# Kernel optimization log

Measured on AMD Instinct MI355X. Metric: run time of the kernel, lower is better.

The kernel has to match this reference:

```python
"""Two consecutive layers of a hybrid post-norm (DeepNorm) decoder trunk.

Each layer has two sub-layers:
  1. Token mixing: a single combined input projection of the normalised residual stream
     whose columns are partitioned into (a) an RWKV-7 time-mixing group (8 heads x 64,
     generalized delta-rule state with data-dependent decay and vector-valued in-context
     learning rate), (b) a DeepSeek-V3-style multi-head latent attention group (8 heads,
     low-rank q and kv latents, decoupled shared rotary key), and (c) two per-channel
     sigmoid gates (one per branch). Each branch is projected to D_MODEL, the branches are
     merged as sigmoid(g_rwkv)*y_rwkv + sigmoid(g_mla)*y_mla, then one output projection.
  2. Channel mixing: gated MLP with a causal depthwise convolution (width 3) between the
     up-projection and the SiLU gate.
Both sub-layers use x <- LayerNorm(alpha*x + f(x)), alpha = (2*DEPTH)**0.25.
16 learned meta tokens are prepended before the first layer and dropped from the output.

Inputs:  x (BATCH, SEQ, D_MODEL) float32, meta tokens (16, D_MODEL), per-layer weights
         stacked along a leading DEPTH axis.
Output:  (BATCH, SEQ, D_MODEL)
"""
import jax, jax.numpy as jnp
from jax import lax
import numpy as np

D_MODEL = 1024
BATCH = 16
SEQ = 4096
DEPTH = 2

N_META = 16

HEAD_DIM = 64
RWKV_HEADS = 8
RWKV_WIDTH = RWKV_HEADS * HEAD_DIM
DECAY_LORA = 64
ICLR_LORA = 64
GATE_LORA = 160
GN_EPS = 64e-5

MLA_HEADS = 8
QK_NOPE_DIM = 64
QK_ROPE_DIM = 32
V_HEAD_DIM = 64
Q_LORA_RANK = 256
KV_LORA_RANK = 256
ROPE_THETA = 10000.0
ATTN_BLOCK = 128
MLA_WIDTH = MLA_HEADS * V_HEAD_DIM

D_FF = 2816
CONV_WIDTH = 3

N_BRANCHES = 2
RWKV_COLS = 3 * RWKV_WIDTH + DECAY_LORA + ICLR_LORA + GATE_LORA
MLA_COLS = Q_LORA_RANK + KV_LORA_RANK + QK_ROPE_DIM
GATE_COLS = N_BRANCHES * D_MODEL
IN_COLS = RWKV_COLS + MLA_COLS + GATE_COLS

DEEPNORM_ALPHA = float((2 * DEPTH) ** 0.25)
DEEPNORM_BETA = float((8 * DEPTH) ** -0.25)
LN_EPS = 1e-5
RMS_EPS = 1e-6


def _layer_norm(x, g, b):
    xf = x.astype(jnp.float32)
    mu = jnp.mean(xf, axis=-1, keepdims=True)
    var = jnp.mean(jnp.square(xf - mu), axis=-1, keepdims=True)
    return ((xf - mu) * lax.rsqrt(var + LN_EPS) * g + b).astype(x.dtype)


def _rms_norm(x, g):
    xf = x.astype(jnp.float32)
    return (xf * lax.rsqrt(jnp.mean(jnp.square(xf), axis=-1, keepdims=True) + RMS_EPS) * g).astype(x.dtype)


def _shift(x, n):
    return jnp.pad(x, ((0, 0), (n, 0), (0, 0)))[:, : x.shape[1]]


def _rope(x, pos):
    half = x.shape[-1] // 2
    inv_freq = ROPE_THETA ** (-jnp.arange(half, dtype=jnp.float32) / half)
    ang = pos.astype(jnp.float32)[:, None] * inv_freq[None, :]
    cos = jnp.cos(ang)[None, :, None, :]
    sin = jnp.sin(ang)[None, :, None, :]
    x1 = x[..., :half].astype(jnp.float32)
    x2 = x[..., half:].astype(jnp.float32)
    return jnp.concatenate([x1 * cos - x2 * sin, x1 * sin + x2 * cos], axis=-1).astype(x.dtype)


def _wkv7_scan(r, decay, k, v, kk, a):
    B, T, H, N = r.shape

    def step(S, inp):
        r_t, w_t, k_t, v_t, kk_t, a_t = inp
        s_kk = jnp.einsum('bhvk,bhk->bhv', S, kk_t)
        S = (S * w_t[:, :, None, :]
             - s_kk[..., :, None] * (kk_t * a_t)[:, :, None, :]
             + v_t[..., :, None] * k_t[:, :, None, :])
        y_t = jnp.einsum('bhvk,bhk->bhv', S, r_t)
        return S, y_t

    xs = tuple(jnp.moveaxis(t, 1, 0) for t in (r, decay, k, v, kk, a))
    S0 = jnp.zeros((B, H, N, N), dtype=r.dtype)
    _, y = lax.scan(step, S0, xs)
    return jnp.moveaxis(y, 0, 1)


def _rwkv7_mix(p, mu, w0, w_lora_up, a0, a_lora_up, g_lora_up, k_k, k_a, r_k, lnx_g, lnx_b):
    B, T, _ = p.shape
    p = p + (_shift(p, 1) - p) * mu
    splits = np.cumsum([RWKV_WIDTH, RWKV_WIDTH, RWKV_WIDTH, DECAY_LORA, ICLR_LORA]).tolist()
    r, k, v, wd, ad, gd = jnp.split(p, splits, axis=-1)
    w_raw = -jax.nn.softplus(-(w0 + jnp.tanh(wd) @ w_lora_up)) - 0.5
    decay = jnp.exp(-jnp.exp(w_raw.astype(jnp.float32))).astype(p.dtype)
    a = jax.nn.sigmoid(a0 + ad @ a_lora_up)
    g = jax.nn.sigmoid(gd) @ g_lora_up

    def heads(t):
        return t.reshape(B, T, RWKV_HEADS, HEAD_DIM)

    kk = heads(k * k_k).astype(jnp.float32)
    kk = (kk / jnp.maximum(jnp.sqrt(jnp.sum(kk * kk, axis=-1, keepdims=True)), 1e-12)).astype(p.dtype)
    k = k * (1.0 + (a - 1.0) * k_a)
    r_h, k_h, v_h, a_h, w_h = heads(r), heads(k), heads(v), heads(a), heads(decay)
    y = _wkv7_scan(r_h, w_h, k_h, v_h, kk, a_h)
    yf = y.astype(jnp.float32)
    ym = jnp.mean(yf, axis=-1, keepdims=True)
    yv = jnp.mean(jnp.square(yf - ym), axis=-1, keepdims=True)
    yn = ((yf - ym) * lax.rsqrt(yv + GN_EPS)).reshape(B, T, RWKV_WIDTH) * lnx_g + lnx_b
    yn = yn.astype(p.dtype)
    bonus = (jnp.sum(r_h * k_h * r_k, axis=-1, keepdims=True) * v_h).reshape(B, T, RWKV_WIDTH)
    return (yn + bonus) * g


def _causal_attention(q, k, v):
    T = q.shape[1]
    scale = 1.0 / float(np.sqrt(q.shape[-1]))
    bounds = [(0, N_META)] + [(s, min(s + ATTN_BLOCK, T)) for s in range(N_META, T, ATTN_BLOCK)]
    outs = []
    for s, e in bounds:
        sc = jnp.einsum('bqhd,bkhd->bhqk', q[:, s:e], k[:, :e],
                        preferred_element_type=jnp.float32) * scale
        causal = jnp.arange(e)[None, :] <= jnp.arange(s, e)[:, None]
        sc = jnp.where(causal[None, None], sc, -jnp.inf)
        probs = jax.nn.softmax(sc, axis=-1).astype(v.dtype)
        outs.append(jnp.einsum('bhqk,bkhd->bqhd', probs, v[:, :e]))
    return jnp.concatenate(outs, axis=1)


def _mla(p, pos, q_norm_g, w_uq, kv_norm_g, w_uk, w_uv):
    B, T, _ = p.shape
    cq, ckv, kr = jnp.split(p, [Q_LORA_RANK, Q_LORA_RANK + KV_LORA_RANK], axis=-1)
    q = (_rms_norm(cq, q_norm_g) @ w_uq).reshape(B, T, MLA_HEADS, QK_NOPE_DIM + QK_ROPE_DIM)
    q = jnp.concatenate([q[..., :QK_NOPE_DIM], _rope(q[..., QK_NOPE_DIM:], pos)], axis=-1)
    ckv = _rms_norm(ckv, kv_norm_g)
    k_nope = (ckv @ w_uk).reshape(B, T, MLA_HEADS, QK_NOPE_DIM)
    v = (ckv @ w_uv).reshape(B, T, MLA_HEADS, V_HEAD_DIM)
    k_rope = _rope(kr[:, :, None, :], pos)
    k = jnp.concatenate([k_nope, jnp.broadcast_to(k_rope, (B, T, MLA_HEADS, QK_ROPE_DIM))], axis=-1)
    return _causal_attention(q, k, v).reshape(B, T, MLA_WIDTH)


def _conv_ffn(x, w_up, conv_w, conv_b, w_down):
    u = x @ w_up
    u = sum(conv_w[CONV_WIDTH - 1 - j] * _shift(u, j) for j in range(CONV_WIDTH)) + conv_b
    gate, val = jnp.split(u, 2, axis=-1)
    return (jax.nn.silu(gate) * val) @ w_down


def setup_inputs(seed: int = 0) -> dict:
    key = jax.random.key(seed)
    ks = iter(list(jax.random.split(key, 48)))
    L = DEPTH
    beta = DEEPNORM_BETA

    def nrm(shape, scale):
        return scale * jax.random.normal(next(ks), shape, jnp.float32)

    def gain(shape):
        return 1.0 + nrm(shape, 0.02)

    def unif(shape, lo, hi):
        return jax.random.uniform(next(ks), shape, jnp.float32, lo, hi)

    return {
        'x': nrm((BATCH, SEQ, D_MODEL), 1.0),
        'meta_tokens': nrm((N_META, D_MODEL), 1.0),
        'ln_in_g': gain((D_MODEL,)),
        'ln_in_b': nrm((D_MODEL,), 0.02),
        'w_in': nrm((L, D_MODEL, IN_COLS), D_MODEL ** -0.5),
        'mu_shift': unif((L, RWKV_COLS), 0.0, 1.0),
        'w0': unif((L, RWKV_WIDTH), -5.0, 1.0),
        'w_lora_up': nrm((L, DECAY_LORA, RWKV_WIDTH), 0.1),
        'a0': nrm((L, RWKV_WIDTH), 0.5),
        'a_lora_up': nrm((L, ICLR_LORA, RWKV_WIDTH), 0.1),
        'g_lora_up': nrm((L, GATE_LORA, RWKV_WIDTH), GATE_LORA ** -0.5),
        'k_k': 0.85 + nrm((L, RWKV_WIDTH), 0.02),
        'k_a': gain((L, RWKV_WIDTH)),
        'r_k': nrm((L, RWKV_HEADS, HEAD_DIM), 0.1),
        'lnx_g': gain((L, RWKV_WIDTH)),
        'lnx_b': nrm((L, RWKV_WIDTH), 0.02),
        'q_norm_g': gain((L, Q_LORA_RANK)),
        'w_uq': nrm((L, Q_LORA_RANK, MLA_HEADS * (QK_NOPE_DIM + QK_ROPE_DIM)), Q_LORA_RANK ** -0.5),
        'kv_norm_g': gain((L, KV_LORA_RANK)),
        'w_uk': nrm((L, KV_LORA_RANK, MLA_HEADS * QK_NOPE_DIM), KV_LORA_RANK ** -0.5),
        'w_uv': nrm((L, KV_LORA_RANK, MLA_HEADS * V_HEAD_DIM), KV_LORA_RANK ** -0.5),
        'w_proj_rwkv': nrm((L, RWKV_WIDTH, D_MODEL), beta * RWKV_WIDTH ** -0.5),
        'w_proj_mla': nrm((L, MLA_WIDTH, D_MODEL), beta * MLA_WIDTH ** -0.5),
        'w_out': nrm((L, D_MODEL, D_MODEL), beta * D_MODEL ** -0.5),
        'ln1_g': gain((L, D_MODEL)),
        'ln1_b': nrm((L, D_MODEL), 0.02),
        'w_up': nrm((L, D_MODEL, 2 * D_FF), D_MODEL ** -0.5),
        'conv_w': nrm((L, CONV_WIDTH, 2 * D_FF), CONV_WIDTH ** -0.5),
        'conv_b': nrm((L, 2 * D_FF), 0.02),
        'w_down': nrm((L, D_FF, D_MODEL), beta * D_FF ** -0.5),
        'ln2_g': gain((L, D_MODEL)),
        'ln2_b': nrm((L, D_MODEL), 0.02),
    }


def reference(x, meta_tokens, ln_in_g, ln_in_b, w_in, mu_shift, w0, w_lora_up, a0, a_lora_up,
              g_lora_up, k_k, k_a, r_k, lnx_g, lnx_b, q_norm_g, w_uq, kv_norm_g, w_uk, w_uv,
              w_proj_rwkv, w_proj_mla, w_out, ln1_g, ln1_b, w_up, conv_w, conv_b, w_down,
              ln2_g, ln2_b):
    B = x.shape[0]
    meta = jnp.broadcast_to(meta_tokens[None].astype(x.dtype), (B, N_META, D_MODEL))
    h = jnp.concatenate([meta, x], axis=1)
    T = h.shape[1]
    pos = jnp.arange(T, dtype=jnp.int32)
    h = _layer_norm(h, ln_in_g, ln_in_b)
    for l in range(DEPTH):
        p = h @ w_in[l]
        p_rwkv, p_mla, p_gate = jnp.split(p, [RWKV_COLS, RWKV_COLS + MLA_COLS], axis=-1)
        y_rwkv = _rwkv7_mix(p_rwkv, mu_shift[l], w0[l], w_lora_up[l], a0[l], a_lora_up[l],
                            g_lora_up[l], k_k[l], k_a[l], r_k[l], lnx_g[l], lnx_b[l])
        y_mla = _mla(p_mla, pos, q_norm_g[l], w_uq[l], kv_norm_g[l], w_uk[l], w_uv[l])
        gate_rwkv, gate_mla = jnp.split(jax.nn.sigmoid(p_gate), N_BRANCHES, axis=-1)
        mixed = gate_rwkv * (y_rwkv @ w_proj_rwkv[l]) + gate_mla * (y_mla @ w_proj_mla[l])
        h = _layer_norm(DEEPNORM_ALPHA * h + mixed @ w_out[l], ln1_g[l], ln1_b[l])
        f = _conv_ffn(h, w_up[l], conv_w[l], conv_b[l], w_down[l])
        h = _layer_norm(DEEPNORM_ALPHA * h + f, ln2_g[l], ln2_b[l])
    return h[:, N_META:]
```

## Files before the change

kernel.hip:

```cpp
#include <hip/hip_runtime.h>
#include <hip/hip_cooperative_groups.h>
#include <cstdio>
#include <cstring>
namespace cg = cooperative_groups;

#ifndef PHMASK
#define PHMASK 0xFFFF
#endif
#ifndef PROBE_HOT
#define PROBE_HOT 0
#endif
#ifndef PROBE_FI
#define PROBE_FI 0
#endif
#ifndef REPMASK
#define REPMASK 0
#endif
typedef unsigned short u16;
using bf16x8 = __attribute__((ext_vector_type(8))) short;
using f32x4 = __attribute__((ext_vector_type(4))) float;

constexpr int B_ = 16, SEQ_ = 4096, NMETA_ = 16, T_ = 4112, M_ = B_ * T_, D_ = 1024;
constexpr int PC_ = 2368;
constexpr int PMLA_ = 1824, PKV_ = 2080, PKR_ = 2336;
// ... 426 lines not shown
  }
  const float ma = wave_sum(sa, lane) * (1.0f / 1024.0f), mb = wave_sum(sb, lane) * (1.0f / 1024.0f);
  float qa = 0.f, qb = 0.f;
#pragma unroll
  for (int i = 0; i < 4; i++) {
    va[i].x -= ma; va[i].y -= ma; va[i].z -= ma; va[i].w -= ma;
    vb[i].x -= mb; vb[i].y -= mb; vb[i].z -= mb; vb[i].w -= mb;
    qa += va[i].x * va[i].x + va[i].y * va[i].y + va[i].z * va[i].z + va[i].w * va[i].w;
    qb += vb[i].x * vb[i].x + vb[i].y * vb[i].y + vb[i].z * vb[i].z + vb[i].w * vb[i].w;
  }
  const float ra = rsqrtf(wave_sum(qa, lane) * (1.0f / 1024.0f) + 1e-5f), rb = rsqrtf(wave_sum(qb, lane) * (1.0f / 1024.0f) + 1e-5f);
#pragma unroll
  for (int i = 0; i < 4; i++) {
    float4 gg = *(const float4*)(g + i * 256 + lane * 4);
    float4 bb = *(const float4*)(b + i * 256 + lane * 4);
    float4 oa, ob;
    oa.x = va[i].x * ra * gg.x + bb.x; oa.y = va[i].y * ra * gg.y + bb.y; oa.z = va[i].z * ra * gg.z + bb.z; oa.w = va[i].w * ra * gg.w + bb.w;
    ob.x = vb[i].x * rb * gg.x + bb.x; ob.y = vb[i].y * rb * gg.y + bb.y; ob.z = vb[i].z * rb * gg.z + bb.z; ob.w = vb[i].w * rb * gg.w + bb.w;
    *(float4*)(dstA + i * 256 + lane * 4) = oa;
    *(float4*)(dstB + i * 256 + lane * 4) = ob;
    if (dbA) {
      *(uint2*)(dbA + i * 256 + lane * 4) = make_uint2(pk2(oa.x, oa.y), pk2(oa.z, oa.w));
      *(uint2*)(dbB + i * 256 + lane * 4) = make_uint2(pk2(ob.x, ob.y), pk2(ob.z, ob.w));
    }
  }
}

struct ScanIn {
  float kk[16][64], wr[16][64], w[16][64], kt[16][64], kka[16][64], v[16][64], g[16][64];
  float c[16][4];
};
struct ScanRaw { uint2 r, k, v, rp, kp, vp, a, g; float4 dec; };

__device__ __forceinline__ ScanRaw scan_fetch(const u16* __restrict__ P, const float* __restrict__ DEC,
                                              const u16* __restrict__ AA, const u16* __restrict__ GG, int rowbase, int t,
                                              int hc) {
  ScanRaw w;
  size_t row = (size_t)(rowbase + t);
  const u16* pp = P + row * PC_ + hc;
  w.r = *(const uint2*)(pp);
  w.k = *(const uint2*)(pp + 512);
  w.v = *(const uint2*)(pp + 1024);
  if (t > 0) {
    w.rp = *(const uint2*)(pp - PC_);
    w.kp = *(const uint2*)(pp - PC_ + 512);
    w.vp = *(const uint2*)(pp - PC_ + 1024);
  } else {
    w.rp = make_uint2(0, 0); w.kp = make_uint2(0, 0); w.vp = make_uint2(0, 0);
  }
  w.dec = *(const float4*)(DEC + row * 512 + hc);
  w.a = *(const uint2*)(AA + row * 512 + hc);
  w.g = *(const uint2*)(GG + row * 512 + hc);
  return w;
}

__device__ __forceinline__ void unpack4(uint2 u, float (&o)[4]) {
  o[0] = bflo(u.x); o[1] = bfhi(u.x); o[2] = bflo(u.y); o[3] = bfhi(u.y);
}

__device__ __forceinline__ void scan_unit(const Params& p, int l, int bh, char* smem, const int tid) {
  const int lane = tid & 63, wave = tid >> 6;
  const int b = bh >> 3, h = bh & 7;
  const int rowbase = b * T_;
  const u16* P = (const u16*)(p.ws + OFF_P);
  const float* DEC = (const float*)(p.ws + OFF_DEC);
  const u16* AA = (const u16*)(p.ws + OFF_AA);
  const u16* GG = (const u16*)(p.ws + OFF_GG);
  u16* YR = (u16*)(p.ws + OFF_AA);
  ScanIn* in = (ScanIn*)smem;
  float(*ybuf)[64] = (float(*)[64])(smem + 2 * sizeof(ScanIn));
  const int tl = tid >> 4, kq = tid & 15, hc = h * 64 + kq * 4;
  float(*cst)[64] = (float(*)[64])(smem + 2 * sizeof(ScanIn) + 16 * 64 * 4);
  if (tid < 64) {
    const float* mu = p.in[5] + (size_t)l * 1824;
    const int ch = h * 64 + tid;
    cst[0][tid] = mu[ch];
    cst[1][tid] = mu[512 + ch];
    cst[2][tid] = mu[1024 + ch];
    cst[3][tid] = p.in[11][l * 512 + ch];
    float ka_ = p.in[12][l * 512 + ch];
    cst[4][tid] = ka_;
    cst[5][tid] = 1.0f - ka_;
    cst[6][tid] = p.in[13][l * 512 + ch];
    cst[7][tid] = p.in[14][l * 512 + ch];
    cst[8][tid] = p.in[15][l * 512 + ch];
  }
  __syncthreads();
  const int rp = lane >> 3, ks = lane & 7, row0 = wave * 16 + rp * 2;
  typedef float f2s __attribute__((ext_vector_type(2)));
  f2s S2[2][4];
#pragma unroll
  for (int i = 0; i < 2; i++)
#pragma unroll
    for (int e = 0; e < 4; e++) S2[i][e] = f2s{0.f, 0.f};

  auto stage = [&](const ScanRaw& w, ScanIn& dst) {
    float r[4], k[4], v[4], rq[4], kp[4], vp[4], a[4], g[4];
    unpack4(w.r, r); unpack4(w.k, k); unpack4(w.v, v);
    unpack4(w.rp, rq); unpack4(w.kp, kp); unpack4(w.vp, vp);
    unpack4(w.a, a); unpack4(w.g, g);
    float dec[4] = {w.dec.x, w.dec.y, w.dec.z, w.dec.w};
    float mu_r[4], mu_k[4], mu_v[4], kkw[4], kaw[4], omk[4], rkw[4];
    *(float4*)mu_r = *(const float4*)&cst[0][kq * 4]; *(float4*)mu_k = *(const float4*)&cst[1][kq * 4];
    *(float4*)mu_v = *(const float4*)&cst[2][kq * 4]; *(float4*)kkw = *(const float4*)&cst[3][kq * 4];
    *(float4*)kaw = *(const float4*)&cst[4][kq * 4]; *(float4*)omk = *(const float4*)&cst[5][kq * 4];
    *(float4*)rkw = *(const float4*)&cst[6][kq * 4];
    float kkr[4], ss = 0.f;
#pragma unroll
    for (int e = 0; e < 4; e++) {
      r[e] = r[e] + (rq[e] - r[e]) * mu_r[e];
      k[e] = k[e] + (kp[e] - k[e]) * mu_k[e];
      v[e] = v[e] + (vp[e] - v[e]) * mu_v[e];
      kkr[e] = k[e] * kkw[e];
      ss += kkr[e] * kkr[e];
    }
    ss = sum16(ss);
    float inv = 1.0f / fmaxf(sqrtf(ss), 1e-12f);
    float c1 = 0.f, c2 = 0.f, c3 = 0.f;
    float kk[4], ktl[4], kka[4], wr[4];
#pragma unroll
    for (int e = 0; e < 4; e++) {
      kk[e] = kkr[e] * inv;
      ktl[e] = k[e] * fmaf(a[e], kaw[e], omk[e]);
      kka[e] = kk[e] * a[e];
      wr[e] = dec[e] * r[e];
      c1 += kka[e] * r[e];
      c2 += ktl[e] * r[e];
      c3 += r[e] * ktl[e] * rkw[e];
    }
    c1 = sum16(c1); c2 = sum16(c2); c3 = sum16(c3);
    *(float4*)&dst.kk[tl][kq * 4] = make_float4(kk[0], kk[1], kk[2], kk[3]);
    *(float4*)&dst.wr[tl][kq * 4] = make_float4(wr[0], wr[1], wr[2], wr[3]);
    *(float4*)&dst.w[tl][kq * 4] = make_float4(dec[0], dec[1], dec[2], dec[3]);
    *(float4*)&dst.kt[tl][kq * 4] = make_float4(ktl[0], ktl[1], ktl[2], ktl[3]);
    *(float4*)&dst.kka[tl][kq * 4] = make_float4(kka[0], kka[1], kka[2], kka[3]);
    *(float4*)&dst.v[tl][kq * 4] = make_float4(v[0], v[1], v[2], v[3]);
    *(float4*)&dst.g[tl][kq * 4] = make_float4(g[0], g[1], g[2], g[3]);
    if (kq == 0) *(float4*)&dst.c[tl][0] = make_float4(c1, c2, c3, 0.f);
  };

  {
    ScanRaw w0 = scan_fetch(P, DEC, AA, GG, rowbase, tl, hc);
    stage(w0, in[0]);
  }
  __syncthreads();
  constexpr int NCH = T_ / 16;
  for (int c = 0; c < NCH; c++) {
    ScanIn& cur = in[c & 1];
    ScanRaw nx;
    const bool have_next = (c + 1 < NCH);
    if (have_next) nx = scan_fetch(P, DEC, AA, GG, rowbase, (c + 1) * 16 + tl, hc);
    {
      typedef float f2 __attribute__((ext_vector_type(2)));
      struct StepIn { float4 kk0, kk1, wr0, wr1, w0, w1, kt0, kt1, ka0, ka1; float2 vv, cc; };
      auto ldstep = [&](int s) {
        StepIn r;
        r.kk0 = *(const float4*)&cur.kk[s][ks * 8]; r.kk1 = *(const float4*)&cur.kk[s][ks * 8 + 4];
        r.wr0 = *(const float4*)&cur.wr[s][ks * 8]; r.wr1 = *(const float4*)&cur.wr[s][ks * 8 + 4];
        r.w0 = *(const float4*)&cur.w[s][ks * 8];   r.w1 = *(const float4*)&cur.w[s][ks * 8 + 4];
        r.kt0 = *(const float4*)&cur.kt[s][ks * 8]; r.kt1 = *(const float4*)&cur.kt[s][ks * 8 + 4];
        r.ka0 = *(const float4*)&cur.kka[s][ks * 8]; r.ka1 = *(const float4*)&cur.kka[s][ks * 8 + 4];
        r.vv = *(const float2*)&cur.v[s][row0];
        r.cc = *(const float2*)&cur.c[s][0];
        return r;
      };
#pragma unroll 1
      for (int s4 = 0; s4 < 16; s4 += 4) {
      float yv[4][2];
#pragma unroll
      for (int u = 0; u < 4; u++) {
        const int s = s4 + u;
        const StepIn in_ = ldstep(s);
        const f2 kk[4] = {{in_.kk0.x, in_.kk0.y}, {in_.kk0.z, in_.kk0.w}, {in_.kk1.x, in_.kk1.y}, {in_.kk1.z, in_.kk1.w}};
        const f2 wr[4] = {{in_.wr0.x, in_.wr0.y}, {in_.wr0.z, in_.wr0.w}, {in_.wr1.x, in_.wr1.y}, {in_.wr1.z, in_.wr1.w}};
        const f2 w[4] = {{in_.w0.x, in_.w0.y}, {in_.w0.z, in_.w0.w}, {in_.w1.x, in_.w1.y}, {in_.w1.z, in_.w1.w}};
        const f2 kt[4] = {{in_.kt0.x, in_.kt0.y}, {in_.kt0.z, in_.kt0.w}, {in_.kt1.x, in_.kt1.y}, {in_.kt1.z, in_.kt1.w}};
        const f2 ka[4] = {{in_.ka0.x, in_.ka0.y}, {in_.ka0.z, in_.ka0.w}, {in_.ka1.x, in_.ka1.y}, {in_.ka1.z, in_.ka1.w}};
        const float vr[2] = {in_.vv.x, in_.vv.y};
        float d1[2], d2[2];
#pragma unroll
        for (int i = 0; i < 2; i++) {
          f2 a = S2[i][0] * kk[0] + S2[i][1] * kk[1];
          f2 a2 = S2[i][2] * kk[2] + S2[i][3] * kk[3];
          f2 bq = S2[i][0] * wr[0] + S2[i][1] * wr[1];
          f2 b2 = S2[i][2] * wr[2] + S2[i][3] * wr[3];
          a += a2; bq += b2;
          d1[i] = a.x + a.y;
          d2[i] = bq.x + bq.y;
        }
        d1[0] = sum8(d1[0]); d1[1] = sum8(d1[1]); d2[0] = sum8(d2[0]); d2[1] = sum8(d2[1]);
#pragma unroll
        for (int i = 0; i < 2; i++) {
          const float skk = d1[i];
          yv[u][i] = d2[i] - skk * in_.cc.x + vr[i] * in_.cc.y;
          const f2 nsk = {-skk, -skk}, vv2 = {vr[i], vr[i]};
#pragma unroll
          for (int e = 0; e < 4; e++) S2[i][e] = S2[i][e] * w[e] + (nsk * ka[e] + vv2 * kt[e]);
        }
      }
      if (ks == 0) {
#pragma unroll
        for (int u = 0; u < 4; u++) *(float2*)&ybuf[s4 + u][row0] = make_float2(yv[u][0], yv[u][1]);
      }
      }
    }
    __syncthreads();
    {
      float4 y4 = *(const float4*)&ybuf[tl][kq * 4];
      float y[4] = {y4.x, y4.y, y4.z, y4.w};
      float mean = sum16(y[0] + y[1] + y[2] + y[3]) * (1.0f / 64.0f);
      float q = 0.f;
#pragma unroll
      for (int e = 0; e < 4; e++) { y[e] -= mean; q += y[e] * y[e]; }
      float rstd = rsqrtf(sum16(q) * (1.0f / 64.0f) + 64e-5f);
      float c3 = cur.c[tl][2];
      float4 v4 = *(const float4*)&cur.v[tl][kq * 4];
      float4 g4 = *(const float4*)&cur.g[tl][kq * 4];
      float vv[4] = {v4.x, v4.y, v4.z, v4.w};
      float gg[4] = {g4.x, g4.y, g4.z, g4.w};
      float o[4], lg[4], lb[4];
      *(float4*)lg = *(const float4*)&cst[7][kq * 4]; *(float4*)lb = *(const float4*)&cst[8][kq * 4];
#pragma unroll
      for (int e = 0; e < 4; e++) o[e] = (y[e] * rstd * lg[e] + lb[e] + c3 * vv[e]) * gg[e];
      size_t row = (size_t)(rowbase + c * 16 + tl);
      *(uint2*)(YR + row * 512 + hc) = make_uint2(pk2(o[0], o[1]), pk2(o[2], o[3]));
    }
    if (have_next) stage(nx, in[(c + 1) & 1]);
    __syncthreads();
  }
}

constexpr int KLD = 104, VLD = 72;
struct AttnSmem { u16 k[2][64 * KLD]; u16 v[2][64 * VLD]; };

__device__ __forceinline__ void attn_unit(const Params& p, int bh, int qi, char* smem, const int tid) {
  const int lane = tid & 63, wave = tid >> 6;
  const int fr = lane & 15, fq = lane >> 4;
  const int b = bh >> 3, h = bh & 7;
  const int rowbase = b * T_;
  u16* P = (u16*)(p.ws + OFF_P);
  const u16* Q = (const u16*)(p.ws + OFF_Q);
  const u16* KN = (const u16*)p.out;
  const u16* VT = (const u16*)p.out + (size_t)M_ * 512;
  const float2* ROPE = (const float2*)(p.ws + OFF_ROPE);
  AttnSmem* sm = (AttnSmem*)smem;
  const int qs = (qi == 0) ? 0 : 16 + (qi - 1) * 128;
  const int qn = (qi == 0) ? 16 : 128;
  const int q0 = qs + wave * 32;
  const bool wave_valid = (wave * 32 < qn);
  const int nkt = (qs + qn - 1) / 64 + 1;

  bf16x8 qf[2][3];
#pragma unroll
  for (int qb = 0; qb < 2; qb++) {
    int query = min(q0 + qb * 16 + fr, T_ - 1);
    const u16* qp = Q + (size_t)(rowbase + query) * 768 + h * 96;
    uint4 a0 = *(const uint4*)(qp + fq * 8);
    uint4 a1 = *(const uint4*)(qp + 32 + fq * 8);
    uint4 own = *(const uint4*)(qp + 64 + fq * 8);
    uint4 oth = *(const uint4*)(qp + 64 + (fq ^ 2) * 8);
    unsigned ow[4] = {own.x, own.y, own.z, own.w};
    unsigned tw[4] = {oth.x, oth.y, oth.z, oth.w};
    unsigned rw[4];
    const float2* rp = ROPE + (size_t)query * 16 + (fq & 1) * 8;
#pragma unroll
    for (int e = 0; e < 4; e++) {
      float2 cs0 = rp[2 * e], cs1 = rp[2 * e + 1];
      float o0 = bflo(ow[e]), o1 = bfhi(ow[e]);
      float t0 = bflo(tw[e]), t1 = bfhi(tw[e]);
      float r0, r1;
      if (fq < 2) { r0 = o0 * cs0.x - t0 * cs0.y; r1 = o1 * cs1.x - t1 * cs1.y; }
      else { r0 = t0 * cs0.y + o0 * cs0.x; r1 = t1 * cs1.y + o1 * cs1.x; }
      rw[e] = pk2(r0, r1);
    }
    uint4 a2 = make_uint4(rw[0], rw[1], rw[2], rw[3]);
    qf[qb][0] = *(bf16x8*)&a0;
    qf[qb][1] = *(bf16x8*)&a1;
    qf[qb][2] = *(bf16x8*)&a2;
  }

  f32x4 O[4][2];
#pragma unroll
  for (int i = 0; i < 4; i++)
#pragma unroll
    for (int j = 0; j < 2; j++) O[i][j] = f32x4{0.f, 0.f, 0.f, 0.f};
  float mrun[2] = {-1e30f, -1e30f}, lrun[2] = {0.f, 0.f};
  const float sc = 1.4426950408889634f / 9.797958971132712f;

  uint4 rk[3], rv[2];
  auto fetch_tile = [&](int kt) {
#pragma unroll
    for (int i = 0; i < 3; i++) {
      int c = tid + 256 * i;
      int key = c / 12, cc = c % 12;
      int t = kt * 64 + key;
      uint4 val = make_uint4(0, 0, 0, 0);
      if (t < T_) {
        size_t row = (size_t)(rowbase + t);
        if (cc < 8) val = *(const uint4*)(KN + row * 512 + h * 64 + cc * 8);
        else val = *(const uint4*)(P + row * PC_ + PKR_ + (cc - 8) * 8);
      }
      rk[i] = val;
    }
#pragma unroll
    for (int i = 0; i < 2; i++) {
      int c = tid + 256 * i;
      int dv = c >> 3, cc = c & 7;
      int t = kt * 64 + cc * 8;
      uint4 val = make_uint4(0, 0, 0, 0);
      if (t < T_) val = *(const uint4*)(VT + ((size_t)bh * 64 + dv) * T_ + t);
      rv[i] = val;
    }
  };
  auto store_tile = [&](int buf) {
#pragma unroll
    for (int i = 0; i < 3; i++) {
      int c = tid + 256 * i;
      int key = c / 12, cc = c % 12;
      *(uint4*)(&sm->k[buf][key * KLD + cc * 8]) = rk[i];
    }
#pragma unroll
    for (int i = 0; i < 2; i++) {
      int c = tid + 256 * i;
      int dv = c >> 3, cc = c & 7;
      *(uint4*)(&sm->v[buf][dv * VLD + cc * 8]) = rv[i];
// ... 235 lines not shown
      zero_acc8(acc);
      ADma al = ADma{(mt < 255) ? HB1 : HB2, 1024, (mt < 255) ? mt * 256 : mt * 256 - HB_SPLIT, 0, ZERO, 0};
      gemm3(acc, al, WL + W_IN, 1024, nt * 128, 1024, smem, tid);
      ACC_COORDS
#pragma unroll
      for (int mi = 0; mi < 8; mi++)
#pragma unroll
        for (int ni = 0; ni < 4; ni++) {
          int col = nt * 128 + wc * 64 + ni * 16 + fq * 4;
          int row = mt * 256 + wr * 128 + mi * 16 + fr;
          if (col < PC_)
            *(uint2*)(P + (size_t)row * PC_ + col) = make_uint2(pk2(acc[mi][ni][0], acc[mi][ni][1]), pk2(acc[mi][ni][2], acc[mi][ni][3]));
        }
    }
    }
    if (kph == 1) {
    PHASE_TID
    {
      const float* qg = p.in[16] + l * 256;
      const float* kvg = p.in[18] + l * 256;
      for (int row = blockIdx.x * 4 + wave; row < M_; row += nblk * 4) {
        u16* pr = P + (size_t)row * PC_;
        uint2 cq = *(const uint2*)(pr + PMLA_ + lane * 4);
        uint2 ckv = *(const uint2*)(pr + PKV_ + lane * 4);
        float a[4], c[4];
        unpack4(cq, a);
        unpack4(ckv, c);
        float s1 = a[0] * a[0] + a[1] * a[1] + a[2] * a[2] + a[3] * a[3];
        float s2 = c[0] * c[0] + c[1] * c[1] + c[2] * c[2] + c[3] * c[3];
        s1 = wave_sum(s1, lane);
        s2 = wave_sum(s2, lane);
        float r1 = rsqrtf(s1 * (1.0f / 256.0f) + 1e-6f), r2 = rsqrtf(s2 * (1.0f / 256.0f) + 1e-6f);
        float4 g1 = *(const float4*)(qg + lane * 4), g2 = *(const float4*)(kvg + lane * 4);
        *(uint2*)(pr + PMLA_ + lane * 4) = make_uint2(pk2(a[0] * r1 * g1.x, a[1] * r1 * g1.y), pk2(a[2] * r1 * g1.z, a[3] * r1 * g1.w));
        *(uint2*)(pr + PKV_ + lane * 4) = make_uint2(pk2(c[0] * r2 * g2.x, c[1] * r2 * g2.y), pk2(c[2] * r2 * g2.z, c[3] * r2 * g2.w));
        if (lane < 16) {
          int t = row % T_;
          float x1 = bf2f(pr[PKR_ + lane]), x2 = bf2f(pr[PKR_ + 16 + lane]);
          float2 cs = ROPE[t * 16 + lane];
          pr[PKR_ + lane] = f2bf(x1 * cs.x - x2 * cs.y);
          pr[PKR_ + 16 + lane] = f2bf(x1 * cs.y + x2 * cs.x);
        }
      }
      const float* mu = p.in[5] + (size_t)l * 1824;
      for (int tile = blockIdx.x; tile < 514 * 12; tile += nblk) {
        int mt = tile / 12, sub = tile % 12, which = sub >> 2, nt = sub & 3;
        f32x4 acc[4][4];
        zero_acc(acc);
        ACC_COORDS
        if (which == 0) {
          AL<3> al{P + 1536, PC_, mt * 128, 0, 64, mu + 1536, 0};
          gemm_loop(acc, al, WL + W_LW, 64, nt * 128, 64, smem, tid);
          const float* w0 = p.in[6] + l * 512;
#pragma unroll
          for (int mi = 0; mi < 4; mi++)
#pragma unroll
            for (int ni = 0; ni < 4; ni++) {
              int col = nt * 128 + wc * 64 + ni * 16 + fr;
              float w0c = w0[col];
#pragma unroll
              for (int j = 0; j < 4; j++) {
                int row = mt * 128 + wr * 64 + mi * 16 + fq * 4 + j;
                float x = -(acc[mi][ni][j] + w0c);
                float sp = fmaxf(x, 0.f) + log1pf(__expf(-fabsf(x)));
                float wraw = -sp - 0.5f;
                DEC[(size_t)row * 512 + col] = __expf(-__expf(wraw));
              }
            }
        } else if (which == 1) {
          AL<3> al{P + 1600, PC_, mt * 128, 0, 64, mu + 1600, 1};
          gemm_loop(acc, al, WL + W_LA, 64, nt * 128, 64, smem, tid);
          const float* a0 = p.in[8] + l * 512;
#pragma unroll
          for (int mi = 0; mi < 4; mi++)
#pragma unroll
            for (int ni = 0; ni < 4; ni++) {
              int col = nt * 128 + wc * 64 + ni * 16 + fr;
              float a0c = a0[col];
#pragma unroll
              for (int j = 0; j < 4; j++) {
                int row = mt * 128 + wr * 64 + mi * 16 + fq * 4 + j;
                AA[(size_t)row * 512 + col] = f2bf(sigmoidf_(acc[mi][ni][j] + a0c));
              }
            }
        } else {
          AL<3> al{P + 1664, PC_, mt * 128, 0, 160, mu + 1664, 2};
          gemm_loop(acc, al, WL + W_LG, 192, nt * 128, 192, smem, tid);
#pragma unroll
          for (int mi = 0; mi < 4; mi++)
#pragma unroll
            for (int ni = 0; ni < 4; ni++) {
              int col = nt * 128 + wc * 64 + ni * 16 + fr;
#pragma unroll
              for (int j = 0; j < 4; j++) {
                int row = mt * 128 + wr * 64 + mi * 16 + fq * 4 + j;
                GG[(size_t)row * 512 + col] = f2bf(acc[mi][ni][j]);
              }
            }
        }
      }
    }
    }
    if (kph == 2) {
    PHASE_TID
    for (int it_ = 0; it_ * nblk < 257 * 14; it_++) {
      int mt, sub;
      if (!map_tile(it_, nblk, 257, 14, mt, sub)) continue;
      f32x4 acc[8][4];
      zero_acc8(acc);
      ACC_COORDS
      if (sub < 6) {
        ADma al{P + PMLA_, PC_, mt * 256, 0, ZERO, 0};
        gemm3(acc, al, WL + W_UQ, 256, sub * 128, 256, smem, tid);
#pragma unroll
        for (int mi = 0; mi < 8; mi++)
#pragma unroll
          for (int ni = 0; ni < 4; ni++) {
            int col = sub * 128 + wc * 64 + ni * 16 + fq * 4;
            int row = mt * 256 + wr * 128 + mi * 16 + fr;
            *(uint2*)(Q + (size_t)row * 768 + col) = make_uint2(pk2(acc[mi][ni][0], acc[mi][ni][1]), pk2(acc[mi][ni][2], acc[mi][ni][3]));
          }
      } else if (sub < 10) {
        int nt = sub - 6;
        ADma al{P + PKV_, PC_, mt * 256, 0, ZERO, 0};
        gemm3(acc, al, WL + W_UK, 256, nt * 128, 256, smem, tid);
#pragma unroll
        for (int mi = 0; mi < 8; mi++)
#pragma unroll
          for (int ni = 0; ni < 4; ni++) {
            int col = nt * 128 + wc * 64 + ni * 16 + fq * 4;
            int row = mt * 256 + wr * 128 + mi * 16 + fr;
            *(uint2*)(KN + (size_t)row * 512 + col) = make_uint2(pk2(acc[mi][ni][0], acc[mi][ni][1]), pk2(acc[mi][ni][2], acc[mi][ni][3]));
          }
      } else {
        int nt = sub - 10;
        ADma al{P + PKV_, PC_, mt * 256, 0, ZERO, 0};
        gemm3<4, false>(acc, al, WL + W_UV, 256, nt * 128, 256, smem, tid);
#pragma unroll
        for (int mi = 0; mi < 8; mi++)
#pragma unroll
          for (int ni = 0; ni < 4; ni++) {
            int col = nt * 128 + wc * 64 + ni * 16 + fr;
            int row = mt * 256 + wr * 128 + mi * 16 + fq * 4;
            int b = row / T_, t = row % T_;
            size_t o = ((size_t)(b * 512 + col)) * T_ + t;
            *(uint2*)(VT + o) = make_uint2(pk2(acc[mi][ni][0], acc[mi][ni][1]), pk2(acc[mi][ni][2], acc[mi][ni][3]));
          }
      }
    }
    }
    if (kph == 3) {
    PHASE_TID
    {
      const int xcd = blockIdx.x & 7;
      const int total = 16 + 16 * 33;
      while (true) {
        if (tid == 0) s_unit = atomicAdd(&CTR[l * 8 + xcd], 1);
        __syncthreads();
        int u = s_unit;
        __syncthreads();
        if (u >= total) break;
        const int tidu = launder(tid);
        if (u < 16) scan_unit(p, l, xcd * 16 + u, smem, tidu);
        else {
          int v = u - 16;
          int g = v / 66, w = v - g * 66;
          attn_unit(p, xcd * 16 + g * 2 + (w & 1), 32 - (w >> 1), smem, tidu);
        }
        __syncthreads();
      }
    }
    }
    if (kph == 4) {
    PHASE_TID
    for (int it_ = 0; it_ * nblk < 257 * 16; it_++) {
      int mt, nt;
      if (!map_tile(it_, nblk, 257, 16, mt, nt)) continue;
      f32x4 acc[8][2];
      unsigned sg[8][2][2];
      ADma alh = ADma{(mt < 255) ? HB1 : HB2, 1024, (mt < 255) ? mt * 256 : mt * 256 - HB_SPLIT, 0, ZERO, 0};
      zero_acc8(acc);
      const int tid1 = launder(tid);
      gemm3(acc, alh, WL + W_G, 1024, nt * 64, 1024, smem, tid1);
#pragma unroll
      for (int mi = 0; mi < 8; mi++)
#pragma unroll
        for (int ni = 0; ni < 2; ni++) {
          sg[mi][ni][0] = pk2(sigmoidf_(acc[mi][ni][0]), sigmoidf_(acc[mi][ni][1]));
          sg[mi][ni][1] = pk2(sigmoidf_(acc[mi][ni][2]), sigmoidf_(acc[mi][ni][3]));
        }
      zero_acc8(acc);
      {
        ADma aly{YR, 512, mt * 256, 0, ZERO, 0};
        const int tid2 = launder(tid);
      gemm3(acc, aly, WL + W_PR, 512, nt * 64, 512, smem, tid2);
      }
{ const int tidq = launder(tid); const int lane = tidq & 63, wave = tidq >> 6; ACC_COORDS
#pragma unroll
      for (int mi = 0; mi < 8; mi++)
#pragma unroll
        for (int ni = 0; ni < 2; ni++) {
          int col = nt * 64 + wc * 32 + ni * 16 + fq * 4;
          int row = mt * 256 + wr * 128 + mi * 16 + fr;
          *(uint2*)(MIX + (size_t)row * 1024 + col) = make_uint2(pk2(bflo(sg[mi][ni][0]) * acc[mi][ni][0], bfhi(sg[mi][ni][0]) * acc[mi][ni][1]),
                                                                 pk2(bflo(sg[mi][ni][1]) * acc[mi][ni][2], bfhi(sg[mi][ni][1]) * acc[mi][ni][3]));
        }
      }
      zero_acc8(acc);
      const int tid3 = launder(tid);
      gemm3(acc, alh, WL + W_G, 1024, 1024 + nt * 64, 1024, smem, tid3);
#pragma unroll
      for (int mi = 0; mi < 8; mi++)
#pragma unroll
        for (int ni = 0; ni < 2; ni++) {
          sg[mi][ni][0] = pk2(sigmoidf_(acc[mi][ni][0]), sigmoidf_(acc[mi][ni][1]));
          sg[mi][ni][1] = pk2(sigmoidf_(acc[mi][ni][2]), sigmoidf_(acc[mi][ni][3]));
        }
      zero_acc8(acc);
      {
        ADma alm{P + PMLA_, PC_, mt * 256, 0, ZERO, 0};
        const int tid4 = launder(tid);
      gemm3(acc, alm, WL + W_PM, 512, nt * 64, 512, smem, tid4);
      }
{ const int tidq = launder(tid); const int lane = tidq & 63, wave = tidq >> 6; ACC_COORDS
#pragma unroll
      for (int mi = 0; mi < 8; mi++)
#pragma unroll
        for (int ni = 0; ni < 2; ni++) {
          int col = nt * 64 + wc * 32 + ni * 16 + fq * 4;
          int row = mt * 256 + wr * 128 + mi * 16 + fr;
          uint2 pm = *(const uint2*)(MIX + (size_t)row * 1024 + col);
          float o0 = bflo(pm.x) + bflo(sg[mi][ni][0]) * acc[mi][ni][0];
          float o1 = bfhi(pm.x) + bfhi(sg[mi][ni][0]) * acc[mi][ni][1];
          float o2 = bflo(pm.y) + bflo(sg[mi][ni][1]) * acc[mi][ni][2];
          float o3 = bfhi(pm.y) + bfhi(sg[mi][ni][1]) * acc[mi][ni][3];
          *(uint2*)(MIX + (size_t)row * 1024 + col) = make_uint2(pk2(o0, o1), pk2(o2, o3));
        }
      }
    }
    }
    if (kph == 5) {
    PHASE_TID
    for (int prb_ = (PROBE_FI ? 0 : 1); prb_ < 2; prb_++)
    for (int it_ = 0; it_ * nblk < 257 * 8; it_++) {
      int mt, nt;
      if (!map_tile(it_, nblk, 257, 8, mt, nt)) continue;
      f32x4 acc[8][4];
      zero_acc8(acc);
      ACC_COORDS
      ADma al{MIX, 1024, mt * 256, 0, ZERO, 0};
      gemm3(acc, al, WL + W_OUT, 1024, nt * 128, 1024, smem, tid);
#pragma unroll
      for (int mi = 0; mi < 8; mi++)
#pragma unroll
        for (int ni = 0; ni < 4; ni++) {
          int col = nt * 128 + wc * 64 + ni * 16 + fq * 4;
          int row = mt * 256 + wr * 128 + mi * 16 + fr;
          float* hp = H + (size_t)row * 1024 + col;
          float* dp = (prb_ == 0) ? (p.out + (size_t)(row & 65535) * 1024 + col) : hp;
          float4 hv = *(const float4*)hp;
          hv.x = ALPHA_ * hv.x + acc[mi][ni][0];
          hv.y = ALPHA_ * hv.y + acc[mi][ni][1];
          hv.z = ALPHA_ * hv.z + acc[mi][ni][2];
          hv.w = ALPHA_ * hv.w + acc[mi][ni][3];
          *(float4*)dp = hv;
        }
    }
    }
    if (kph == 6) {
    PHASE_TID
    for (int row = (blockIdx.x * 4 + wave) * 2; row < M_; row += nblk * 8)
      ln_row2(H + (size_t)row * 1024, H + (size_t)(row + 1) * 1024, p.in[24] + l * 1024, p.in[25] + l * 1024, H + (size_t)row * 1024, H + (size_t)(row + 1) * 1024, lane, HBH + (size_t)row * 1024, HBH + (size_t)(row + 1) * 1024);
    }
    if (kph == 7) {
    PHASE_TID
    {
      const float* cw = p.in[27] + (size_t)l * 3 * 5632;
      const float* cb = p.in[28] + (size_t)l * 5632;
#if PROBE_HOT
      for (int it_ = 0; it_ * nblk < 272 * 44; it_++) {
        int rest, nt;
        if (!map_tile(it_, nblk, 272, 44, rest, nt)) continue;
        f32x4 acc[8][4];
        zero_acc8(acc);
#if PROBE_HOT == 1
        ADma al{HBH, 1024, 0, 0, ZERO, 1, p.ws};
        gemm3(acc, al, WL + W_UP, 1024, 0, 1024, smem, tid);
#else
        int it = rest % 17, b = rest / 17;
        ADma al{HBH, 1024, b * T_, 254 * it - 2, ZERO, 1, p.ws};
        gemm3(acc, al, WL + W_UP, 1024, nt * 128, 1024, smem, tid);
#endif
        float sacc = 0.f;
#pragma unroll
        for (int mi = 0; mi < 8; mi++)
#pragma unroll
          for (int ni = 0; ni < 4; ni++) sacc += acc[mi][ni][0] + acc[mi][ni][1] + acc[mi][ni][2] + acc[mi][ni][3];
        if (sacc == 12345.678f) ACT[tid] = 0;
      }
#endif
      for (int it_ = 0; it_ * nblk < 272 * 44; it_++) {
        int rest, nt;
        if (!map_tile(it_, nblk, 272, 44, rest, nt)) continue;
        int it = rest % 17, b = rest / 17;
        int t0 = 254 * it - 2;
        f32x4 acc[8][4];
        zero_acc8(acc);
        ADma al{HBH, 1024, b * T_, t0, ZERO, 1, p.ws};
        gemm3(acc, al, WL + W_UP, 1024, nt * 128, 1024, smem, launder(tid));
        ACC_COORDS
        float(*ut)[132] = (float(*)[132])smem;
        const int tidh = launder(tid);
        const int c = tidh & 63, rg = tidh >> 6;
        const int gcol = nt * 64 + c, vcol = DFF_ + nt * 64 + c;
        const float g0 = cw[gcol], g1 = cw[5632 + gcol], g2 = cw[2 * 5632 + gcol], gb = cb[gcol];
        const float v0 = cw[vcol], v1 = cw[5632 + vcol], v2 = cw[2 * 5632 + vcol], vb = cb[vcol];
#pragma unroll 1
        for (int half = 0; half < 2; half++) {
          float carry = 0.f;
          if (half == 1) carry = ut[126 + (tid >> 7)][tid & 127];
          __syncthreads();
          if (half == 1) ut[tid >> 7][tid & 127] = carry;
// ... 126 lines not shown
```

Baseline: 12.12 ms.

## Pin scan units to fixed workgroups and prefetch next-step scan operands

The RWKV scan inner loop now loads the kk/wr operands for the next timestep one step ahead, so the LDS load latency overlaps with the current step's math. In phase 3, the scan units are no longer claimed through the atomic work queue. The first 16 workgroups on each XCD run a scan statically, then join the attention queue. A set of partner workgroups skips the attention queue entirely, presumably so the scan-running CUs get more resources. This changes the load balance between scan and attention work, and it idles some workgroups during attention.

```diff
diff --git a/kernel.hip b/kernel.hip
--- a/kernel.hip
+++ b/kernel.hip
@@ -602,25 +602,29 @@
     if (have_next) nx = scan_fetch(P, DEC, AA, GG, rowbase, (c + 1) * 16 + tl, hc);
     {
       typedef float f2 __attribute__((ext_vector_type(2)));
+      struct StepA { float4 kk0, kk1, wr0, wr1; };
       struct StepIn { float4 kk0, kk1, wr0, wr1, w0, w1, kt0, kt1, ka0, ka1; float2 vv, cc; };
-      auto ldstep = [&](int s) {
-        StepIn r;
+      auto ldA = [&](int s) {
+        StepA r;
         r.kk0 = *(const float4*)&cur.kk[s][ks * 8]; r.kk1 = *(const float4*)&cur.kk[s][ks * 8 + 4];
         r.wr0 = *(const float4*)&cur.wr[s][ks * 8]; r.wr1 = *(const float4*)&cur.wr[s][ks * 8 + 4];
-        r.w0 = *(const float4*)&cur.w[s][ks * 8];   r.w1 = *(const float4*)&cur.w[s][ks * 8 + 4];
-        r.kt0 = *(const float4*)&cur.kt[s][ks * 8]; r.kt1 = *(const float4*)&cur.kt[s][ks * 8 + 4];
-        r.ka0 = *(const float4*)&cur.kka[s][ks * 8]; r.ka1 = *(const float4*)&cur.kka[s][ks * 8 + 4];
-        r.vv = *(const float2*)&cur.v[s][row0];
-        r.cc = *(const float2*)&cur.c[s][0];
         return r;
       };
+      StepA nxa = ldA(0);
 #pragma unroll 1
       for (int s4 = 0; s4 < 16; s4 += 4) {
       float yv[4][2];
 #pragma unroll
       for (int u = 0; u < 4; u++) {
         const int s = s4 + u;
-        const StepIn in_ = ldstep(s);
+        StepIn in_;
+        in_.kk0 = nxa.kk0; in_.kk1 = nxa.kk1; in_.wr0 = nxa.wr0; in_.wr1 = nxa.wr1;
+        in_.vv = *(const float2*)&cur.v[s][row0];
+        in_.cc = *(const float2*)&cur.c[s][0];
+        in_.w0 = *(const float4*)&cur.w[s][ks * 8];   in_.w1 = *(const float4*)&cur.w[s][ks * 8 + 4];
+        in_.kt0 = *(const float4*)&cur.kt[s][ks * 8]; in_.kt1 = *(const float4*)&cur.kt[s][ks * 8 + 4];
+        in_.ka0 = *(const float4*)&cur.kka[s][ks * 8]; in_.ka1 = *(const float4*)&cur.kka[s][ks * 8 + 4];
+        nxa = ldA((s + 1) & 15);
         const f2 kk[4] = {{in_.kk0.x, in_.kk0.y}, {in_.kk0.z, in_.kk0.w}, {in_.kk1.x, in_.kk1.y}, {in_.kk1.z, in_.kk1.w}};
         const f2 wr[4] = {{in_.wr0.x, in_.wr0.y}, {in_.wr0.z, in_.wr0.w}, {in_.wr1.x, in_.wr1.y}, {in_.wr1.z, in_.wr1.w}};
         const f2 w[4] = {{in_.w0.x, in_.w0.y}, {in_.w0.z, in_.w0.w}, {in_.w1.x, in_.w1.y}, {in_.w1.z, in_.w1.w}};
@@ -1162,22 +1166,25 @@
     if (kph == 3) {
     PHASE_TID
     {
-      const int xcd = blockIdx.x & 7;
-      const int total = 16 + 16 * 33;
-      while (true) {
-        if (tid == 0) s_unit = atomicAdd(&CTR[l * 8 + xcd], 1);
+      const int xcd = blockIdx.x & 7, loc = blockIdx.x >> 3;
+      const int total = 16 * 33;
+      const bool scan_wg = (loc < 16), partner = (loc >= (nblk >> 4) && loc < (nblk >> 4) + 16);
+      if (scan_wg) {
+        scan_unit(p, l, xcd * 16 + loc, smem, launder(tid));
         __syncthreads();
-        int u = s_unit;
-        __syncthreads();
-        if (u >= total) break;
-        const int tidu = launder(tid);
-        if (u < 16) scan_unit(p, l, xcd * 16 + u, smem, tidu);
-        else {
-          int v = u - 16;
+      }
+      if (!partner) {
+        while (true) {
+          if (tid == 0) s_unit = atomicAdd(&CTR[l * 8 + xcd], 1);
+          __syncthreads();
+          int v = s_unit;
+          __syncthreads();
+          if (v >= total) break;
+          const int tidu = launder(tid);
           int g = v / 66, w = v - g * 66;
           attn_unit(p, xcd * 16 + g * 2 + (w & 1), 32 - (w >> 1), smem, tidu);
-        }
-        __syncthreads();
+          __syncthreads();
+        }
       }
     }
     }
```

Result: faster. 11.34 ms (-6.4%).
